# Kernel optimization log

Measured on AMD Instinct MI355X. Metric: run time of the kernel, lower is better.

Reference implementation:

```python
"""Two-layer hybrid decoder trunk with parallel gated token mixers.

Each layer does the following:
  h = RMSNorm(x)
  one combined input projection h @ w_in, whose columns are partitioned into
    [GDN q|k|v (3*1024), GDN output gate z (1024), GDN decay logits a (8), GDN beta logits b (8),
     RG-LRU input x (1024), RG-LRU gelu-gate y (1024), merge gate GDN (2048), merge gate LRU (2048)]
  branch A: gated DeltaNet (width-4 causal depthwise conv + SiLU on q/k/v, L2-normalised q/k,
            per-head decay g = -exp(A_log)*softplus(a+dt_bias), beta = sigmoid(b), chunked delta rule,
            per-head RMSNorm gated by SiLU(z)) -> 1024 wide
  branch B: Griffin recurrent block (width-4 causal depthwise conv, RG-LRU with block-diagonal gates,
            associative scan over positions, multiplied by GeLU(y)) -> 1024 wide
  each branch is projected to D_MODEL, merged by per-channel sigmoid gates from h, then one output projection
  x = x + merged @ w_out
  x = x + relu(RMSNorm(x) @ w_up)^2 @ w_down
Final RMSNorm.

Input x: (BATCH, SEQ, D_MODEL) float32. Output: (BATCH, SEQ, D_MODEL).
"""
import jax, jax.numpy as jnp
from jax import lax
import numpy as np

D_MODEL = 2048
BATCH = 4
SEQ = 4096
DEPTH = 2

GDN_HEADS = 8
GDN_HEAD_DIM = 128
GDN_WIDTH = GDN_HEADS * GDN_HEAD_DIM
GDN_CHUNK = 64
CONV_WIDTH = 4
LRU_WIDTH = 1024
LRU_BLOCKS = 8
LRU_BLOCK_DIM = LRU_WIDTH // LRU_BLOCKS
LRU_C = 8.0
D_FF = 4 * D_MODEL
N_BRANCHES = 2
RMS_EPS = 1e-6
L2_EPS = 1e-6

SPLIT_SIZES = (3 * GDN_WIDTH, GDN_WIDTH, GDN_HEADS, GDN_HEADS, LRU_WIDTH, LRU_WIDTH, D_MODEL, D_MODEL)
IN_COLS = 3 * GDN_WIDTH + GDN_WIDTH + 2 * GDN_HEADS + 2 * LRU_WIDTH + N_BRANCHES * D_MODEL


def rms_norm(x, gain):
    xf = x.astype(jnp.float32)
    y = xf * lax.rsqrt(jnp.mean(xf * xf, axis=-1, keepdims=True) + RMS_EPS)
    return (y * gain.astype(jnp.float32)).astype(x.dtype)


def l2_normalize(x):
    return x * lax.rsqrt(jnp.sum(x * x, axis=-1, keepdims=True) + L2_EPS)


def causal_depthwise_conv(x, w):
    width = w.shape[0]
    seq = x.shape[1]
    xp = jnp.pad(x, ((0, 0), (width - 1, 0), (0, 0)))
    y = xp[:, 0:seq, :] * w[0]
    for j in range(1, width):
        y = y + xp[:, j:j + seq, :] * w[j]
    return y


def gated_delta_rule_chunked(q, k, v, g, beta):
    """Chunked gated delta rule.
    S_t = exp(g_t) S_{t-1} (I - beta_t k_t k_t^T) + beta_t k_t v_t^T ;  o_t = S_t^T q_t
    q, k: (B, H, S, dk) L2-normalised; v: (B, H, S, dv); g: (B, H, S) log-decay <= 0; beta: (B, H, S).
    Returns (B, H, S, dv)."""
    bsz, heads, seq, dk = q.shape
    dv = v.shape[-1]
    c = GDN_CHUNK
    n = seq // c
    q = q * (dk ** -0.5)

    def chunks(t):
        return t.reshape((bsz, heads, n, c) + t.shape[3:])

    q, k, v, g, beta = chunks(q), chunks(k), chunks(v), chunks(g), chunks(beta)
    g = jnp.cumsum(g, axis=-1)
    k_beta = k * beta[..., None]
    v_beta = v * beta[..., None]
    causal = jnp.tril(jnp.ones((c, c), dtype=bool))
    strict = jnp.tril(jnp.ones((c, c), dtype=bool), -1)
    diff = g[..., :, None] - g[..., None, :]
    decay = jnp.where(causal, jnp.exp(jnp.where(causal, diff, 0.0)), 0.0)
    lower = jnp.where(strict, jnp.einsum('bhnid,bhnjd->bhnij', k_beta, k) * decay, 0.0)
    eye = jnp.eye(c, dtype=q.dtype)
    t_inv = lax.linalg.triangular_solve(eye + lower, jnp.broadcast_to(eye, lower.shape),
                                        left_side=True, lower=True, unit_diagonal=True)
    u = jnp.einsum('bhnij,bhnjv->bhniv', t_inv, v_beta)
    w = jnp.einsum('bhnij,bhnjk->bhnik', t_inv, k_beta * jnp.exp(g)[..., None])
    qk = jnp.where(causal, jnp.einsum('bhnid,bhnjd->bhnij', q, k) * decay, 0.0)
    q_dec = q * jnp.exp(g)[..., None]
    g_last = g[..., -1]
    k_dec = k * jnp.exp(g_last[..., None] - g)[..., None]

    xs = (jnp.moveaxis(u, 2, 0), jnp.moveaxis(w, 2, 0), jnp.moveaxis(qk, 2, 0),
          jnp.moveaxis(q_dec, 2, 0), jnp.moveaxis(k_dec, 2, 0), jnp.moveaxis(g_last, 2, 0))

    def step(state, inp):
        u_n, w_n, qk_n, qd_n, kd_n, gl_n = inp
        v_new = u_n - jnp.einsum('bhck,bhkv->bhcv', w_n, state)
        out = (jnp.einsum('bhck,bhkv->bhcv', qd_n, state)
               + jnp.einsum('bhij,bhjv->bhiv', qk_n, v_new))
        state = state * jnp.exp(gl_n)[..., None, None] + jnp.einsum('bhck,bhcv->bhkv', kd_n, v_new)
        return state, out

    state0 = jnp.zeros((bsz, heads, dk, dv), dtype=q.dtype)
    _, out = lax.scan(step, state0, xs)
    return jnp.moveaxis(out, 0, 2).reshape(bsz, heads, seq, dv)


def gated_deltanet_branch(qkv, z, a, b, conv_w, a_log, dt_bias, norm_gain):
    bsz, seq, _ = qkv.shape
    f32 = jnp.float32
    qkv = jax.nn.silu(causal_depthwise_conv(qkv, conv_w))
    q, k, v = jnp.split(qkv, 3, axis=-1)

    def to_heads(t):
        return t.reshape(bsz, seq, GDN_HEADS, GDN_HEAD_DIM).transpose(0, 2, 1, 3).astype(f32)

    q = l2_normalize(to_heads(q))
    k = l2_normalize(to_heads(k))
    v = to_heads(v)
    g = -jnp.exp(a_log.astype(f32)) * jax.nn.softplus(a.astype(f32) + dt_bias.astype(f32))
    beta = jax.nn.sigmoid(b.astype(f32))
    o = gated_delta_rule_chunked(q, k, v, g.transpose(0, 2, 1), beta.transpose(0, 2, 1))
    o = rms_norm(o.transpose(0, 2, 1, 3), norm_gain)
    o = o.astype(z.dtype) * jax.nn.silu(z).reshape(bsz, seq, GDN_HEADS, GDN_HEAD_DIM)
    return o.reshape(bsz, seq, GDN_WIDTH)


def rglru_branch(xb, yb, conv_w, conv_b, w_gate_a, b_gate_a, w_gate_x, b_gate_x, lam):
    bsz, seq, _ = xb.shape
    f32 = jnp.float32
    xc = causal_depthwise_conv(xb, conv_w) + conv_b
    xh = xc.reshape(bsz, seq, LRU_BLOCKS, LRU_BLOCK_DIM)
    r = jax.nn.sigmoid(jnp.einsum('bsni,nij->bsnj', xh, w_gate_a).reshape(bsz, seq, LRU_WIDTH) + b_gate_a)
    i = jax.nn.sigmoid(jnp.einsum('bsni,nij->bsnj', xh, w_gate_x).reshape(bsz, seq, LRU_WIDTH) + b_gate_x)
    log_a = -LRU_C * r.astype(f32) * jax.nn.softplus(-lam.astype(f32))
    a = jnp.exp(log_a)
    bterm = jnp.sqrt(-jnp.expm1(2.0 * log_a)) * (i * xc).astype(f32)

    def combine(left, right):
        a_l, b_l = left
        a_r, b_r = right
        return a_l * a_r, a_r * b_l + b_r

    _, h = lax.associative_scan(combine, (a, bterm), axis=1)
    return h.astype(xb.dtype) * jax.nn.gelu(yb)


def hybrid_layer(x, attn_norm, w_in, gdn_conv_w, gdn_a_log, gdn_dt_bias, gdn_norm,
                 lru_conv_w, lru_conv_b, lru_w_a, lru_b_a, lru_w_x, lru_b_x, lru_lambda,
                 w_branch_gdn, w_branch_lru, w_out, mlp_norm, w_up, w_down):
    h = rms_norm(x, attn_norm)
    proj = h @ w_in
    offsets = []
    acc = 0
    for s in SPLIT_SIZES[:-1]:
        acc += s
        offsets.append(acc)
    qkv, z, a, b, xb, yb, gate_gdn, gate_lru = jnp.split(proj, offsets, axis=-1)
    o_gdn = gated_deltanet_branch(qkv, z, a, b, gdn_conv_w, gdn_a_log, gdn_dt_bias, gdn_norm)
    o_lru = rglru_branch(xb, yb, lru_conv_w, lru_conv_b, lru_w_a, lru_b_a, lru_w_x, lru_b_x, lru_lambda)
    merged = (jax.nn.sigmoid(gate_gdn) * (o_gdn @ w_branch_gdn)
              + jax.nn.sigmoid(gate_lru) * (o_lru @ w_branch_lru))
    x = x + merged @ w_out
    h = rms_norm(x, mlp_norm)
    x = x + jnp.square(jax.nn.relu(h @ w_up)) @ w_down
    return x


def setup_inputs(seed: int = 0) -> dict:
    key = jax.random.key(seed)
    ks = jax.random.split(key, 24)
    f32 = jnp.float32
    d, l = D_MODEL, DEPTH

    def normal(k, shape, scale):
        return jax.random.normal(k, shape, f32) * scale

    def gain(k, shape):
        return 1.0 + 0.02 * jax.random.normal(k, shape, f32)

    x = normal(ks[0], (BATCH, SEQ, d), 1.0)
    attn_norm = gain(ks[1], (l, d))
    w_in = normal(ks[2], (l, d, IN_COLS), d ** -0.5)
    gdn_conv_w = normal(ks[3], (l, CONV_WIDTH, 3 * GDN_WIDTH), CONV_WIDTH ** -0.5)
    gdn_a_log = jnp.log(jax.random.uniform(ks[4], (l, GDN_HEADS), f32, 1.0, 16.0))
    dt = jnp.exp(jax.random.uniform(ks[5], (l, GDN_HEADS), f32, np.log(1e-3), np.log(1e-1)))
    gdn_dt_bias = dt + jnp.log(-jnp.expm1(-dt))
    gdn_norm = gain(ks[6], (l, GDN_HEAD_DIM))
    lru_conv_w = normal(ks[7], (l, CONV_WIDTH, LRU_WIDTH), CONV_WIDTH ** -0.5)
    lru_conv_b = normal(ks[8], (l, LRU_WIDTH), 0.01)
    lru_w_a = normal(ks[9], (l, LRU_BLOCKS, LRU_BLOCK_DIM, LRU_BLOCK_DIM), LRU_BLOCK_DIM ** -0.5)
    lru_b_a = normal(ks[10], (l, LRU_WIDTH), 0.01)
    lru_w_x = normal(ks[11], (l, LRU_BLOCKS, LRU_BLOCK_DIM, LRU_BLOCK_DIM), LRU_BLOCK_DIM ** -0.5)
    lru_b_x = normal(ks[12], (l, LRU_WIDTH), 0.01)
    a0 = jax.random.uniform(ks[13], (l, LRU_WIDTH), f32, 0.9, 0.999)
    s0 = a0 ** (1.0 / LRU_C)
    lru_lambda = jnp.log(s0) - jnp.log1p(-s0)
    w_branch_gdn = normal(ks[14], (l, GDN_WIDTH, d), GDN_WIDTH ** -0.5)
    w_branch_lru = normal(ks[15], (l, LRU_WIDTH, d), LRU_WIDTH ** -0.5)
    w_out = normal(ks[16], (l, d, d), d ** -0.5)
    mlp_norm = gain(ks[17], (l, d))
    w_up = normal(ks[18], (l, d, D_FF), d ** -0.5)
    w_down = normal(ks[19], (l, D_FF, d), D_FF ** -0.5)
    final_norm = gain(ks[20], (d,))
    return {'x': x, 'attn_norm': attn_norm, 'w_in': w_in, 'gdn_conv_w': gdn_conv_w,
            'gdn_a_log': gdn_a_log, 'gdn_dt_bias': gdn_dt_bias, 'gdn_norm': gdn_norm,
            'lru_conv_w': lru_conv_w, 'lru_conv_b': lru_conv_b, 'lru_w_a': lru_w_a, 'lru_b_a': lru_b_a,
            'lru_w_x': lru_w_x, 'lru_b_x': lru_b_x, 'lru_lambda': lru_lambda,
            'w_branch_gdn': w_branch_gdn, 'w_branch_lru': w_branch_lru, 'w_out': w_out,
            'mlp_norm': mlp_norm, 'w_up': w_up, 'w_down': w_down, 'final_norm': final_norm}


def reference(x, attn_norm, w_in, gdn_conv_w, gdn_a_log, gdn_dt_bias, gdn_norm,
              lru_conv_w, lru_conv_b, lru_w_a, lru_b_a, lru_w_x, lru_b_x, lru_lambda,
              w_branch_gdn, w_branch_lru, w_out, mlp_norm, w_up, w_down, final_norm):
    for layer in range(DEPTH):
        x = hybrid_layer(x, attn_norm[layer], w_in[layer], gdn_conv_w[layer], gdn_a_log[layer],
                         gdn_dt_bias[layer], gdn_norm[layer], lru_conv_w[layer], lru_conv_b[layer],
                         lru_w_a[layer], lru_b_a[layer], lru_w_x[layer], lru_b_x[layer], lru_lambda[layer],
                         w_branch_gdn[layer], w_branch_lru[layer], w_out[layer], mlp_norm[layer],
                         w_up[layer], w_down[layer])
    return rms_norm(x, final_norm)
```

## Files before the change

kernel.hip:

```cpp
#include <hip/hip_runtime.h>
#include <hip/hip_cooperative_groups.h>
#include <cstdio>
#include <cstdint>
namespace cg = cooperative_groups;

#ifndef PHMASK
#define PHMASK 0xFFFF
#endif
#ifndef REPMASK
#define REPMASK 0
#endif
#ifndef REPSEL
#define REPSEL 0
#endif
#define NREP(x) ((REPSEL == (x)) ? 2 : 1)
#ifndef ONE_LAUNCH
#define ONE_LAUNCH 1
#endif

#define LAS __attribute__((address_space(3)))
typedef unsigned short bf16_t;
typedef short bf16x8 __attribute__((ext_vector_type(8)));
typedef float f32x4 __attribute__((ext_vector_type(4)));
typedef float f32x2 __attribute__((ext_vector_type(2)));
// ... 45 lines not shown
#define XCD_BAR_WORDS 3456
#define XB_SPIN_CAP (1u << 18)

__device__ __forceinline__ unsigned xb_ld(unsigned* p)              { return __hip_atomic_load(p, __ATOMIC_RELAXED, __HIP_MEMORY_SCOPE_AGENT); }
__device__ __forceinline__ unsigned xb_add(unsigned* p, unsigned v) { return __hip_atomic_fetch_add(p, v, __ATOMIC_RELAXED, __HIP_MEMORY_SCOPE_AGENT); }
__device__ __forceinline__ unsigned xb_xcc_id() { return (unsigned)__builtin_amdgcn_s_getreg((3 << 11) | 20) & 0xFu; }
#define XB_SPIN(cond, bar) do { unsigned _sp = 0; while (cond) { __builtin_amdgcn_s_sleep(1); \
    if ((++_sp & 255u) == 0u) { if (xb_ld(&(bar)[XB_TMO])) break; if (_sp > XB_SPIN_CAP) { atomicAdd(&(bar)[XB_TMO], 1u); break; } } } } while (0)

struct XcdBarrier {
    unsigned* bar; unsigned x;
    volatile LAS unsigned* st;
};

__device__ __forceinline__ XcdBarrier xcd_barrier_post(unsigned* bar, volatile LAS unsigned* st) {
    XcdBarrier b; b.bar = bar; b.x = xb_xcc_id(); b.st = st;
    if (threadIdx.x == 0) (void)xb_add(&bar[XB_XCNT(b.x)], 1u);
    return b;
}
__device__ __forceinline__ void xcd_barrier_complete(unsigned* bar, unsigned x, unsigned& nloc, unsigned& nx) {
    const unsigned G = gridDim.x * gridDim.y * gridDim.z;
    unsigned sum, cnt, mine, sp = 0u;
    for (;;) {
        sum = 0u; cnt = 0u; mine = 0u;
#pragma unroll
        for (unsigned j = 0; j < 16; ++j) { const unsigned c = xb_ld(&bar[XB_XCNT(j)]); sum += c; cnt += (c > 0u) ? 1u : 0u; mine = (j == x) ? c : mine; }
        if (sum == G) break;
        __builtin_amdgcn_s_sleep(1);
        if ((++sp & 255u) == 0u) { if (xb_ld(&bar[XB_TMO])) break; if (sp > XB_SPIN_CAP) { atomicAdd(&bar[XB_TMO], 1u); break; } }
    }
    nloc = mine > 0u ? mine : 1u; nx = cnt > 0u ? cnt : 1u;
}

__device__ __forceinline__ void xcd_barrier(const XcdBarrier& b) {
    asm volatile("s_waitcnt vmcnt(0)" ::: "memory");
    __syncthreads();
    if (threadIdx.x == 0) {
        unsigned* bar = b.bar;
        __builtin_amdgcn_s_waitcnt(0);
        unsigned nloc = b.st[0], nx = b.st[1];
        if (nloc == 0u) { xcd_barrier_complete(bar, b.x, nloc, nx); b.st[0] = nloc; b.st[1] = nx; }
        const unsigned old = xb_add(&bar[XB_XSUB(b.x)], 1u);
        const unsigned gen = old / nloc;
        if (old + 1u == (gen + 1u) * nloc) {
            __builtin_amdgcn_fence(__ATOMIC_RELEASE, "agent");
            asm volatile("s_waitcnt vmcnt(0)" ::: "memory");
            const unsigned og = xb_add(&bar[XB_TOP], 1u);
            const unsigned tg = og / nx;
            if (og + 1u == (tg + 1u) * nx) xb_add(&bar[XB_TOPGEN], 1u);
            else XB_SPIN(xb_ld(&bar[XB_TOPGEN]) == tg, bar);
            __builtin_amdgcn_fence(__ATOMIC_ACQUIRE, "agent");
            xb_add(&bar[XB_XGEN(b.x)], 1u);
            asm volatile("s_waitcnt vmcnt(0)" ::: "memory");
        } else {
            XB_SPIN(xb_ld(&bar[XB_XGEN(b.x)]) == gen, bar);
            __builtin_amdgcn_fence(__ATOMIC_ACQUIRE, "agent");
            asm volatile("s_waitcnt vmcnt(0)" ::: "memory");
        }
    }
    __syncthreads();
}


namespace pg8 {
constexpr int BM = 256, BK = 64, HALF = 128, HTB = HALF * BK * 2, STAGE_BYTES = 8 * HTB, NXCD = 8, WGM = 8;
__host__ __device__ __forceinline__ int lds_byte(int r, int c) { const int st = (r >> 4) * 2 + (c >> 5), rr = r & 15, cc = c & 31, ob = rr * 64 + cc * 2; return st * 1024 + (ob ^ (((ob >> 9) & 1) << 5)); }
__host__ __device__ __forceinline__ void stage_rc(int b, int& R, int& C) { const int st = b / 1024, sb = b % 1024, swz = sb ^ (((sb >> 9) & 1) << 5); R = (st >> 1) * 16 + swz / 64; C = (st & 1) * 32 + (swz % 64) / 2; }
__host__ __device__ __forceinline__ int perm32(int rho) { const int n = rho >> 4, i = rho & 15; return 8 * (i >> 2) + 4 * n + (i & 3); }

struct Unit { int pm, pn; };
struct Gemm { const bf16_t* A; const bf16_t* Bt; int M, N, K; };

struct StaticOrder {
    int nM, nN, nwg, G, c;
    __host__ __device__ void init(int M, int N, int G_, int c_) { nM = M / BM; nN = N / BM; nwg = nM * nN; G = G_; c = c_; }
    __host__ __device__ bool next(int i, Unit& u) const {
        const long L = (long)i * G + c; if (L >= nwg) return false;
        int wgid = (int)L; { const int q = nwg / NXCD, r = nwg % NXCD, xcd = wgid % NXCD, off = wgid / NXCD; wgid = (xcd < r ? xcd * (q + 1) : r * (q + 1) + (xcd - r) * q) + off; }
        const int nig = WGM * nN, gid = wgid / nig, fm = gid * WGM, gsz = (nM - fm) < WGM ? (nM - fm) : WGM;
        u.pm = fm + ((wgid % nig) % gsz); u.pn = (wgid % nig) / gsz; return true;
    }
    __device__ __forceinline__ void a_ready(const Unit&) const {}
    __device__ __forceinline__ void done(const Unit&) const {}
};

template <class Epi, class Sched, bool ALIGN_EPI = false, bool SP2 = false>
__device__ __forceinline__ void gemm_phase(LAS unsigned char* lds, const Gemm g, const Sched& S, const Epi& E, const int tid_) {
    const int tid = tid_, wid = __builtin_amdgcn_readfirstlane(tid >> 6), lane = tid & 63, wr = wid >> 2, wc = wid & 3, fr = lane & 15, fq = lane >> 4;
    const int K = g.K, nt = K / BK;
    unsigned voffA[2], voffB[2];
#pragma unroll
    for (int i = 0; i < 2; ++i) { int R, C; stage_rc(tid * 16 + i * 8192, R, C); const int Rb = Epi::PERM ? ((R & ~31) + perm32(R & 31)) : R;
        voffA[i] = (unsigned)(R * K + C) * 2u; voffB[i] = (unsigned)(Rb * K + C) * 2u; }
    const size_t kstep = (size_t)(BK * 2);
    const size_t hstep = (size_t)HALF * K * 2;
    const size_t tstep = 2 * hstep;
    const unsigned ldsw = (unsigned)wid * 1024u;
    const int aoff = lds_byte(wr * 64 + fr, fq * 8), boff = lds_byte(wc * 32 + fr, fq * 8);
#define PG8_SA(b, h) (((b) * 2 + (h)) * HTB)
#define PG8_SB(b, h) ((4 + (b) * 2 + (h)) * HTB)
#define PG8_STAGE(bufoff, gbase, voff) do { _Pragma("unroll") for (int _i = 0; _i < 2; ++_i) \
        __builtin_amdgcn_global_load_lds((const unsigned*)((const char*)(gbase) + (voff)[_i]), (LAS unsigned*)(lds + (bufoff) + ldsw + _i * 8192), 16, 0, 0); } while (0)
#define PG8_LDA(dst, b, h) do { _Pragma("unroll") for (int m = 0; m < 4; ++m) _Pragma("unroll") for (int k = 0; k < 2; ++k) dst[m][k] = *(const LAS bf16x8*)(lds + PG8_SA(b, h) + aoff + m * 2048 + k * 1024); } while (0)
#define PG8_LDB(dst, b, h) do { _Pragma("unroll") for (int n = 0; n < 2; ++n) _Pragma("unroll") for (int k = 0; k < 2; ++k) dst[n][k] = *(const LAS bf16x8*)(lds + PG8_SB(b, h) + boff + n * 2048 + k * 1024); } while (0)
#define PG8_MMA(ai, bj, At, Bt) do { __builtin_amdgcn_s_setprio(1); _Pragma("unroll") for (int m = 0; m < 4; ++m) _Pragma("unroll") for (int n = 0; n < 2; ++n) _Pragma("unroll") for (int k = 0; k < 2; ++k) \
        acc[ai][bj][m][n] = __builtin_amdgcn_mfma_f32_16x16x32_bf16(Bt[n][k], At[m][k], acc[ai][bj][m][n], 0, 0, 0); __builtin_amdgcn_s_setprio(0); } while (0)
#define PG8_WAIT_V(n) asm volatile("s_waitcnt vmcnt(" #n ")" ::: "memory")
#define PG8_WAIT_L(n) asm volatile("s_waitcnt lgkmcnt(" #n ")" ::: "memory")
#define PG8_BAR __builtin_amdgcn_s_barrier()
#define PG8_SCHED __builtin_amdgcn_sched_barrier(0)
    Unit cur, nxt; int ui = 0;
    if (!S.next(0, cur)) return;
    f32x4 acc[2][2][4][2];
#pragma unroll
    for (int a = 0; a < 2; ++a)
#pragma unroll
        for (int b = 0; b < 2; ++b)
#pragma unroll
            for (int m = 0; m < 4; ++m)
#pragma unroll
                for (int n = 0; n < 2; ++n) acc[a][b][m][n] = (f32x4){0.f, 0.f, 0.f, 0.f};
    bf16x8 At[4][2], B0[2][2], B1[2][2];
    const char* cA = (const char*)g.A + (size_t)cur.pm * tstep; const char* cB = (const char*)g.Bt + (size_t)cur.pn * tstep;
    S.a_ready(cur);
    if constexpr (SP2) {
        PG8_STAGE(PG8_SB(0, 0), cB, voffB); PG8_STAGE(PG8_SB(0, 1), cB + hstep, voffB); PG8_STAGE(PG8_SA(0, 0), cA, voffA); PG8_STAGE(PG8_SA(0, 1), cA + hstep, voffA);
        if (wr == 1) PG8_BAR;
        PG8_WAIT_V(2); PG8_BAR;
        PG8_STAGE(PG8_SB(1, 0), cB + kstep, voffB); PG8_STAGE(PG8_SA(1, 0), cA + kstep, voffA); PG8_STAGE(PG8_SB(1, 1), cB + hstep + kstep, voffB);
        PG8_WAIT_V(6); PG8_BAR;
    } else {
        PG8_STAGE(PG8_SB(0, 0), cB, voffB); PG8_STAGE(PG8_SA(0, 0), cA, voffA); PG8_STAGE(PG8_SB(0, 1), cB + hstep, voffB); PG8_STAGE(PG8_SA(0, 1), cA + hstep, voffA);
        if (wr == 1) PG8_BAR;
        PG8_WAIT_V(4); PG8_BAR;
        PG8_STAGE(PG8_SB(1, 0), cB + kstep, voffB); PG8_STAGE(PG8_SA(1, 0), cA + kstep, voffA); PG8_STAGE(PG8_SB(1, 1), cB + hstep + kstep, voffB);
        PG8_WAIT_V(6); PG8_BAR;
    }
    for (;;) {
        const bool has_next = S.next(ui + 1, nxt);
        const char* nA = has_next ? (const char*)g.A + (size_t)nxt.pm * tstep : cA; const char* nB = has_next ? (const char*)g.Bt + (size_t)nxt.pn * tstep : cB;
        for (int t = 0; t < nt; t += 2) {
            const bool last = (t == nt - 2);
            const char* a1 = cA + (size_t)(t + 1) * kstep;
            const char* a2 = last ? nA : cA + (size_t)(t + 2) * kstep; const char* b2 = last ? nB : cB + (size_t)(t + 2) * kstep;
            const char* a3 = a2 + kstep; const char* b3 = b2 + kstep;
            if (last && has_next) S.a_ready(nxt);
            if constexpr (SP2) {
            PG8_LDB(B0, 0, 0); PG8_LDB(B1, 0, 1); PG8_SCHED; PG8_LDA(At, 0, 0); PG8_STAGE(PG8_SA(1, 1), a1 + hstep, voffA);
            PG8_WAIT_V(8); PG8_WAIT_L(0); PG8_BAR; PG8_MMA(0, 0, At, B0); PG8_MMA(0, 1, At, B1); PG8_BAR; PG8_SCHED;
            PG8_LDA(At, 0, 1); PG8_STAGE(PG8_SB(0, 0), b2, voffB); PG8_STAGE(PG8_SB(0, 1), b2 + hstep, voffB); PG8_STAGE(PG8_SA(0, 0), a2, voffA);
            PG8_WAIT_V(8); PG8_WAIT_L(0); PG8_BAR; PG8_MMA(1, 0, At, B0); PG8_MMA(1, 1, At, B1); PG8_BAR; PG8_SCHED;
            PG8_LDB(B0, 1, 0); PG8_LDB(B1, 1, 1); PG8_SCHED; PG8_LDA(At, 1, 0); PG8_STAGE(PG8_SA(0, 1), a2 + hstep, voffA);
            PG8_WAIT_V(8); PG8_WAIT_L(0); PG8_BAR; PG8_MMA(0, 0, At, B0); PG8_MMA(0, 1, At, B1); PG8_BAR; PG8_SCHED;
            PG8_LDA(At, 1, 1); PG8_STAGE(PG8_SB(1, 0), b3, voffB); PG8_STAGE(PG8_SB(1, 1), b3 + hstep, voffB); PG8_STAGE(PG8_SA(1, 0), a3, voffA);
            PG8_WAIT_V(8); PG8_WAIT_L(0); PG8_BAR; PG8_MMA(1, 0, At, B0); PG8_MMA(1, 1, At, B1); PG8_BAR; PG8_SCHED;
            } else {
            PG8_LDB(B0, 0, 0); PG8_SCHED; PG8_LDA(At, 0, 0); PG8_STAGE(PG8_SA(1, 1), a1 + hstep, voffA);
            PG8_WAIT_L(8); PG8_BAR; PG8_WAIT_L(0); PG8_MMA(0, 0, At, B0); PG8_BAR; PG8_SCHED;
            PG8_LDB(B1, 0, 1); PG8_STAGE(PG8_SB(0, 0), b2, voffB);
            PG8_BAR; PG8_WAIT_L(0); PG8_MMA(0, 1, At, B1); PG8_BAR;
            PG8_LDA(At, 0, 1); PG8_STAGE(PG8_SA(0, 0), a2, voffA);
            PG8_BAR; PG8_WAIT_L(0); PG8_MMA(1, 0, At, B0); PG8_BAR; PG8_SCHED;
            PG8_STAGE(PG8_SB(0, 1), b2 + hstep, voffB);
            PG8_WAIT_V(6); PG8_BAR; PG8_MMA(1, 1, At, B1); PG8_BAR;
            PG8_LDB(B0, 1, 0); PG8_SCHED; PG8_LDA(At, 1, 0); PG8_STAGE(PG8_SA(0, 1), a2 + hstep, voffA);
            PG8_WAIT_L(8); PG8_BAR; PG8_WAIT_L(0); PG8_MMA(0, 0, At, B0); PG8_BAR; PG8_SCHED;
// ... 19 lines not shown
        cur = nxt; cA = nA; cB = nB; ++ui;
        if constexpr (ALIGN_EPI) { if (wr == 1) PG8_BAR; }
    }
    PG8_WAIT_V(0);
    if constexpr (!ALIGN_EPI) { if (wr == 0) PG8_BAR; }
    PG8_BAR;
#undef PG8_SA
#undef PG8_SB
#undef PG8_STAGE
#undef PG8_LDA
#undef PG8_LDB
#undef PG8_MMA
#undef PG8_WAIT_V
#undef PG8_WAIT_L
#undef PG8_BAR
#undef PG8_SCHED
}
}

constexpr int T_ = 16384, D_ = 2048, SEQ_ = 4096, NPROJ = 10240, INC = 10256, DFF = 8192;
constexpr size_t MiB = (size_t)1 << 20;
constexpr size_t WS_G = 0;
constexpr size_t WS_BETA = MiB / 2;
constexpr size_t WS_AGGA = 1 * MiB;
constexpr size_t WS_AGGB = 2 * MiB;
__device__ __forceinline__ size_t WS_LWA_(int l) { return l ? 144 * MiB : 3 * MiB; }
__device__ __forceinline__ size_t WS_LWX_(int l) { return l ? 144 * MiB + 512 * 1024 : 3 * MiB + 512 * 1024; }
__device__ __forceinline__ size_t WS_WOUT_(int l) { return l ? 128 * MiB : 8 * MiB; }
__device__ __forceinline__ size_t WS_WBG_(int l) { return l ? 136 * MiB : 16 * MiB; }
__device__ __forceinline__ size_t WS_WBL_(int l) { return l ? 140 * MiB : 20 * MiB; }
__device__ __forceinline__ size_t WS_WIN_(int l) { return l ? 88 * MiB : 536 * MiB; }
constexpr size_t WS_CTL = 5 * MiB;
constexpr size_t WS_EGL = 4 * MiB;
constexpr size_t WS_H = 152 * MiB;
constexpr size_t WS_U = 152 * MiB, WS_W = 184 * MiB, WS_MG = 152 * MiB;
constexpr size_t WS_QKV = 216 * MiB;
constexpr size_t WS_Z = 312 * MiB;
constexpr size_t WS_XB = 344 * MiB;
constexpr size_t WS_YB = 376 * MiB;
constexpr size_t WS_SG = 408 * MiB;
constexpr size_t WS_ORAW = 280 * MiB;
constexpr size_t WS_OG = 216 * MiB, WS_OL = 248 * MiB;
constexpr size_t WS_UF = 216 * MiB;
constexpr size_t WS_QD = 536 * MiB, WS_KDT = 568 * MiB, WS_QK = 600 * MiB;
constexpr size_t WS_WUP = 24 * MiB, WS_WDN = 56 * MiB;
constexpr size_t WS_END = 616 * MiB;
constexpr int LDS_BYTES = 131072 + 4096;

struct Args { const float* in[21]; float* out; unsigned char* ws; int ph_lo, ph_hi; };
typedef const __attribute__((address_space(4))) Args* KA;

struct EpiProj {
    static constexpr bool PERM = true;
    unsigned char* ws;
    __device__ __forceinline__ void operator()(const f32x4 (&acc)[2][2][4][2], const pg8::Unit& u, int wr, int wc, int fr, int fq) const {
        const int pn = u.pn; bf16_t* base; int ldc, colt; bool sig = false;
        if (pn < 12) { base = (bf16_t*)(ws + WS_QKV); ldc = 3072; colt = pn * 256; }
        else if (pn < 16) { base = (bf16_t*)(ws + WS_Z); ldc = 1024; colt = (pn - 12) * 256; }
        else if (pn < 20) { base = (bf16_t*)(ws + WS_XB); ldc = 1024; colt = (pn - 16) * 256; }
        else if (pn < 24) { base = (bf16_t*)(ws + WS_YB); ldc = 1024; colt = (pn - 20) * 256; }
        else { base = (bf16_t*)(ws + WS_SG); ldc = 4096; colt = (pn - 24) * 256; sig = true; }
        const int row0 = u.pm * 256 + wr * 64 + fr, col0 = colt + wc * 32 + 8 * fq;
#pragma unroll
        for (int ai = 0; ai < 2; ++ai)
#pragma unroll
            for (int m = 0; m < 4; ++m) { bf16_t* rowp = base + (size_t)(row0 + ai * 128 + m * 16) * ldc + col0;
#pragma unroll
                for (int bj = 0; bj < 2; ++bj) { f32x4 v0 = acc[ai][bj][m][0], v1 = acc[ai][bj][m][1];
                    if (sig) {
#pragma unroll
                        for (int j = 0; j < 4; ++j) { v0[j] = sigmoidf_(v0[j]); v1[j] = sigmoidf_(v1[j]); } }
                    u32x4 w; w.x = cvt_pk_bf16(v0[0], v0[1]); w.y = cvt_pk_bf16(v0[2], v0[3]); w.z = cvt_pk_bf16(v1[0], v1[1]); w.w = cvt_pk_bf16(v1[2], v1[3]);
                    *(u32x4*)(rowp + bj * 128) = w; } }
    }
};
struct EpiNull { static constexpr bool PERM = true; float* o;
    __device__ __forceinline__ void operator()(const f32x4 (&acc)[2][2][4][2], const pg8::Unit& u, int wr, int wc, int fr, int fq) const { if (acc[0][0][0][0][0] == 12345.678f) o[0] = 1.f; } };
struct EpiGate {
    static constexpr bool PERM = true;
    const bf16_t* sg; bf16_t* mg; int add;
    __device__ __forceinline__ void operator()(const f32x4 (&acc)[2][2][4][2], const pg8::Unit& u, int wr, int wc, int fr, int fq) const {
        const int row0 = u.pm * 256 + wr * 64 + fr, col0 = u.pn * 256 + wc * 32 + 8 * fq;
#pragma unroll
        for (int ai = 0; ai < 2; ++ai) {
            u32x4 gwv[4][2], pwv[4][2];
#pragma unroll
            for (int m = 0; m < 4; ++m) { const size_t r = (size_t)(row0 + ai * 128 + m * 16);
#pragma unroll
                for (int bj = 0; bj < 2; ++bj) { gwv[m][bj] = *(const u32x4*)(sg + r * 4096 + col0 + bj * 128);
                    pwv[m][bj] = add ? *(const u32x4*)(mg + r * 2048 + col0 + bj * 128) : (u32x4){0u, 0u, 0u, 0u}; } }
            asm volatile("" ::: "memory");
#pragma unroll
            for (int m = 0; m < 4; ++m) { const size_t r = (size_t)(row0 + ai * 128 + m * 16);
#pragma unroll
                for (int bj = 0; bj < 2; ++bj) {
                    float gf[8], pf[8], of[8]; unpack8(gwv[m][bj], gf); unpack8(pwv[m][bj], pf);
                    const f32x4 v0 = acc[ai][bj][m][0], v1 = acc[ai][bj][m][1];
#pragma unroll
                    for (int j = 0; j < 4; ++j) { of[j] = gf[j] * v0[j] + pf[j]; of[4 + j] = gf[4 + j] * v1[j] + pf[4 + j]; }
                    *(u32x4*)(mg + r * 2048 + col0 + bj * 128) = pack8(of); } }
            asm volatile("" ::: "memory");
        }
    }
};
struct EpiRes {
    static constexpr bool PERM = false;
    const float* res; float* out;
    __device__ __forceinline__ void operator()(const f32x4 (&acc)[2][2][4][2], const pg8::Unit& u, int wr, int wc, int fr, int fq) const {
        const int row0 = u.pm * 256 + wr * 64 + fr, col0 = u.pn * 256 + wc * 32 + 4 * fq;
#pragma unroll
        for (int ai = 0; ai < 2; ++ai) {
            f32x4 r[4][2][2];
#pragma unroll
            for (int m = 0; m < 4; ++m) { const size_t off = (size_t)(row0 + ai * 128 + m * 16) * 2048 + col0;
#pragma unroll
                for (int bj = 0; bj < 2; ++bj)
#pragma unroll
                    for (int n = 0; n < 2; ++n) r[m][bj][n] = *(const f32x4*)(res + off + bj * 128 + n * 16); }
            asm volatile("" ::: "memory");
#pragma unroll
            for (int m = 0; m < 4; ++m) { const size_t off = (size_t)(row0 + ai * 128 + m * 16) * 2048 + col0;
#pragma unroll
                for (int bj = 0; bj < 2; ++bj)
#pragma unroll
                    for (int n = 0; n < 2; ++n) *(f32x4*)(out + off + bj * 128 + n * 16) = r[m][bj][n] + acc[ai][bj][m][n]; }
            asm volatile("" ::: "memory");
        }
    }
};
struct EpiRelu2 {
    static constexpr bool PERM = true;
    bf16_t* O;
    __device__ __forceinline__ void operator()(const f32x4 (&acc)[2][2][4][2], const pg8::Unit& u, int wr, int wc, int fr, int fq) const {
        const int row0 = u.pm * 256 + wr * 64 + fr, col0 = u.pn * 256 + wc * 32 + 8 * fq;
#pragma unroll
        for (int ai = 0; ai < 2; ++ai)
#pragma unroll
            for (int m = 0; m < 4; ++m) { bf16_t* rowp = O + (size_t)(row0 + ai * 128 + m * 16) * DFF + col0;
#pragma unroll
                for (int bj = 0; bj < 2; ++bj) { f32x4 v0 = acc[ai][bj][m][0], v1 = acc[ai][bj][m][1];
#pragma unroll
                    for (int j = 0; j < 4; ++j) { const float a = fmaxf(v0[j], 0.f), b = fmaxf(v1[j], 0.f); v0[j] = a * a; v1[j] = b * b; }
                    u32x4 w; w.x = cvt_pk_bf16(v0[0], v0[1]); w.y = cvt_pk_bf16(v0[2], v0[3]); w.z = cvt_pk_bf16(v1[0], v1[1]); w.w = cvt_pk_bf16(v1[2], v1[3]);
                    *(u32x4*)(rowp + bj * 128) = w; } }
    }
};

__device__ __forceinline__ void transpose_tile(const float* src, size_t ldw, bf16_t* dst, size_t ldk, float* scr, int lane) {
    f32x4 v[8];
#pragma unroll
    for (int i = 0; i < 8; ++i) v[i] = __builtin_nontemporal_load((const f32x4*)(src + (size_t)((lane >> 3) + 8 * i) * ldw + 4 * (lane & 7)));
#pragma unroll
    for (int i = 0; i < 8; ++i) *(f32x4*)(scr + ((lane >> 3) + 8 * i) * 32 + (((lane & 7) ^ i) << 2)) = v[i];
    LDS_WAIT();
    const int c = lane & 7;
#pragma unroll
    for (int j = 0; j < 4; ++j) { const int n = (lane >> 3) + 8 * j; const float* s = scr + (8 * c) * 32 + ((((n >> 2) ^ c) << 2) | (n & 3));
        u32x4 o; o.x = cvt_pk_bf16(s[0 * 32], s[1 * 32]); o.y = cvt_pk_bf16(s[2 * 32], s[3 * 32]); o.z = cvt_pk_bf16(s[4 * 32], s[5 * 32]); o.w = cvt_pk_bf16(s[6 * 32], s[7 * 32]);
        *(u32x4*)(dst + (size_t)n * ldk + 8 * c) = o; }
    LDS_WAIT();
}
__device__ __forceinline__ void transpose_item(const float* W, int K, int N, bf16_t* WT, int item, float* scr, int lane) {
    const int nblk = N / 32, kb = item / nblk, nb = item % nblk;
    transpose_tile(W + (size_t)(64 * kb) * N + 32 * nb, (size_t)N, WT + (size_t)(32 * nb) * K + 64 * kb, (size_t)K, scr, lane);
}

__device__ __forceinline__ void phase_a(KA a, int layer, const float* xin, unsigned char* lds, const int tid_, const int bid_) {
    const int tid = tid_, lane = tid & 63, wave = tid >> 6;
    const int gw = bid_ * 8 + wave, NGW = gridDim.x * 8;
    unsigned char* ws = a->ws;
    float* scr = (float*)(lds + wave * 16384);
    const float* w_in = a->in[2] + (size_t)layer * D_ * INC;
    {
        constexpr int I_IN = 32 * 320, I_OUT = 32 * 64, I_BR = 16 * 64, I_L = 64;
        constexpr int NIT = I_IN + I_OUT + 2 * I_BR + 2 * I_L;
        for (int it = gw; it < NIT; it += NGW) {
            int r = it; const float* sp; bf16_t* dp; size_t ldw, ldk;
            if (r < I_IN) { const int kb = r / 320, nb = r % 320; const int sc = 32 * nb + (nb >= 128 ? 16 : 0);
                sp = w_in + (size_t)(64 * kb) * INC + sc; ldw = INC; dp = (bf16_t*)(ws + WS_WIN_(layer)) + (size_t)(32 * nb) * D_ + 64 * kb; ldk = D_; }
            else { r -= I_IN; const float* W; bf16_t* WT; int K, N;
                if (r < I_OUT) { W = a->in[16] + (size_t)layer * D_ * D_; K = D_; N = D_; WT = (bf16_t*)(ws + WS_WOUT_(layer)); }
                else { r -= I_OUT;
                    if (r < I_BR) { W = a->in[14] + (size_t)layer * 1024 * D_; K = 1024; N = D_; WT = (bf16_t*)(ws + WS_WBG_(layer)); }
                    else { r -= I_BR;
                        if (r < I_BR) { W = a->in[15] + (size_t)layer * 1024 * D_; K = 1024; N = D_; WT = (bf16_t*)(ws + WS_WBL_(layer)); }
                        else { r -= I_BR; K = 128; N = 128;
                            if (r < I_L) { const int n = r >> 3; W = a->in[9] + (size_t)(layer * 8 + n) * 16384; WT = (bf16_t*)(ws + WS_LWA_(layer)) + n * 16384; r &= 7; }
                            else { r -= I_L; const int n = r >> 3; W = a->in[11] + (size_t)(layer * 8 + n) * 16384; WT = (bf16_t*)(ws + WS_LWX_(layer)) + n * 16384; r &= 7; } } } }
                const int nblk = N / 32, kb = r / nblk, nb = r % nblk;
                sp = W + (size_t)(64 * kb) * N + 32 * nb; ldw = N; dp = WT + (size_t)(32 * nb) * K + 64 * kb; ldk = K; }
            transpose_tile(sp, ldw, dp, ldk, scr, lane);
            asm volatile("" ::: "memory");
        }
    }
    __syncthreads();
    bf16_t* WlT = (bf16_t*)lds;
    for (int idx = tid; idx < D_ * 16; idx += 512) { const int k = idx >> 4, j = idx & 15; WlT[j * 2056 + k] = bf16_1(w_in[(size_t)k * INC + 4096 + j]); }
    __syncthreads();
    const float* gain = a->in[1] + (size_t)layer * D_;
    f32x4 gn[8];
#pragma unroll
    for (int j = 0; j < 8; ++j) gn[j] = ((const f32x4*)gain)[64 * j + lane];
    const int fr = lane & 15, fq = lane >> 4;
    const float a_log = a->in[4][layer * 8 + (fr & 7)], dtb = a->in[5][layer * 8 + (fr & 7)];
    bf16_t* H = (bf16_t*)(ws + WS_H);
    float* G = (float*)(ws + WS_G); float* BETA = (float*)(ws + WS_BETA);
    for (int grp = gw; grp < T_ / 8; grp += NGW) {
        const int row0 = grp * 8;
        for (int r8 = 0; r8 < 8; ++r8) {
            const int m = row0 + r8;
            const f32x4* xr = (const f32x4*)(xin + (size_t)m * D_) + lane;
            f32x4 v[8]; float ss = 0.f;
#pragma unroll
            for (int j = 0; j < 8; ++j) { v[j] = xr[64 * j]; ss += (v[j].x * v[j].x + v[j].y * v[j].y) + (v[j].z * v[j].z + v[j].w * v[j].w); }
            ss = wave_sum(ss);
            const float rstd = rsqrtf(ss * (1.0f / D_) + 1e-6f);
            u32x2* o8 = (u32x2*)(H + (size_t)m * D_) + lane;
#pragma unroll
            for (int j = 0; j < 8; ++j) { v[j] = v[j] * rstd * gn[j]; u32x2 w; w.x = cvt_pk_bf16(v[j].x, v[j].y); w.y = cvt_pk_bf16(v[j].z, v[j].w); o8[64 * j] = w; }
        }
        asm volatile("s_waitcnt vmcnt(0)" ::: "memory");
        f32x4 acc = (f32x4){0.f, 0.f, 0.f, 0.f};
        const bf16_t* arow = H + (size_t)(row0 + (fr & 7)) * D_ + 8 * fq;
#pragma unroll 4
        for (int kb = 0; kb < 8; ++kb) {
            bf16x8 A[8];
#pragma unroll
            for (int q = 0; q < 8; ++q) A[q] = *(const bf16x8*)(arow + 32 * (kb * 8 + q));
#pragma unroll
            for (int q = 0; q < 8; ++q) acc = __builtin_amdgcn_mfma_f32_16x16x32_bf16(A[q], *(const bf16x8*)(WlT + fr * 2056 + 32 * (kb * 8 + q) + 8 * fq), acc, 0, 0, 0);
        }
        if (fq < 2) {
#pragma unroll
            for (int j = 0; j < 4; ++j) { const int m = row0 + 4 * fq + j;
                if (fr < 8) G[(size_t)m * 8 + fr] = -expf(a_log) * softplusf_(acc[j] + dtb);
                else BETA[(size_t)m * 8 + (fr - 8)] = sigmoidf_(acc[j]); }
        }
    }
}

__device__ __forceinline__ void phase_g(KA a, int layer, const float* x1, unsigned char* lds, const int tid_, const int bid_) {
// ... 348 lines not shown
            for (int q = 0; q < 4; ++q) { const f32x4 b4 = *(const f32x4*)(lcw + 4 * 128 + 16 * sub + 4 * q); xc[4 * q] = b4.x; xc[4 * q + 1] = b4.y; xc[4 * q + 2] = b4.z; xc[4 * q + 3] = b4.w; }
#pragma unroll
            for (int j = 0; j < 4; ++j) {
                const float vm = (s - 3 + j >= 0) ? 1.0f : 0.0f;
                float x[16]; unpack8(xr[j][0], x); unpack8(xr[j][1], x + 8);
#pragma unroll
                for (int q = 0; q < 4; ++q) { const f32x4 w4 = *(const f32x4*)(lcw + j * 128 + 16 * sub + 4 * q) * vm; xc[4 * q] += w4.x * x[4 * q]; xc[4 * q + 1] += w4.y * x[4 * q + 1]; xc[4 * q + 2] += w4.z * x[4 * q + 2]; xc[4 * q + 3] += w4.w * x[4 * q + 3]; }
            }
#pragma unroll
            for (int q = 0; q < 4; ++q) *(f32x4*)(XCF + tl * 132 + 16 * sub + 4 * q) = (f32x4){xc[4 * q], xc[4 * q + 1], xc[4 * q + 2], xc[4 * q + 3]};
            *(u32x4*)(XCB + tl * 136 + 16 * sub) = pack8(xc); *(u32x4*)(XCB + tl * 136 + 16 * sub + 8) = pack8(xc + 8);
            if (P3) { CP[((tid >> 7) * 128 + (tid & 127)) * 2] = Ap; CP[((tid >> 7) * 128 + (tid & 127)) * 2 + 1] = Bp; }
        }
        __syncthreads();
        {
            f32x4 accA[4], accX[4];
#pragma unroll
            for (int tile = 0; tile < 4; ++tile) { accA[tile] = (f32x4){0.f, 0.f, 0.f, 0.f}; accX[tile] = (f32x4){0.f, 0.f, 0.f, 0.f};
#pragma unroll
                for (int ks = 0; ks < 4; ++ks) { const bf16x8 A = *(const bf16x8*)(XCB + (tile * 16 + fr) * 136 + ks * 32 + fq * 8);
                    accA[tile] = __builtin_amdgcn_mfma_f32_16x16x32_bf16(A, Ba[ks], accA[tile], 0, 0, 0);
                    accX[tile] = __builtin_amdgcn_mfma_f32_16x16x32_bf16(A, Bx[ks], accX[tile], 0, 0, 0); } }
            const int chl = 16 * wave + fr;
#pragma unroll
            for (int tile = 0; tile < 4; ++tile)
#pragma unroll
                for (int j = 0; j < 4; ++j) { const int tok = tile * 16 + fq * 4 + j;
                    const float r = sigmoidf_(accA[tile][j] + ba), ig = sigmoidf_(accX[tile][j] + bx);
                    const float la = -8.0f * r * spl; const float av = __expf(la);
                    const float bt = __builtin_sqrtf(fmaxf(1.0f - av * av, 0.f)) * ig * XCF[tok * 132 + chl];
                    AL[tok * 132 + chl] = av; XCF[tok * 132 + chl] = bt; }
        }
        __syncthreads();
        {
            const int chl = tid & 127, seg = tid >> 7, t0 = seg * 16;
            float av[16], bv[16];
#pragma unroll
            for (int t = 0; t < 16; ++t) { av[t] = AL[(t0 + t) * 132 + chl]; bv[t] = XCF[(t0 + t) * 132 + chl]; }
            float hl = 0.f, Pl = 1.f;
#pragma unroll
            for (int t = 0; t < 16; ++t) { hl = av[t] * hl + bv[t]; Pl *= av[t]; }
            SEG[(seg * 128 + chl) * 2] = Pl; SEG[(seg * 128 + chl) * 2 + 1] = hl;
            __syncthreads();
            if (P3) {
                float h = 0.f;
#pragma unroll
                for (int part = 0; part < 4; ++part) h = CP[(part * 128 + chl) * 2] * h + CP[(part * 128 + chl) * 2 + 1];
#pragma unroll
                for (int s2 = 0; s2 < 3; ++s2) { if (s2 < seg) h = SEG[(s2 * 128 + chl) * 2] * h + SEG[(s2 * 128 + chl) * 2 + 1]; }
#pragma unroll
                for (int t = 0; t < 16; ++t) { h = av[t] * h + bv[t]; XCF[(t0 + t) * 132 + chl] = h; }
            } else if (tid < 128) {
                float h = 0.f, P = 1.f;
#pragma unroll
                for (int s2 = 0; s2 < 4; ++s2) { const float Ps = SEG[(s2 * 128 + tid) * 2], hs = SEG[(s2 * 128 + tid) * 2 + 1]; h = Ps * h + hs; P *= Ps; }
                AGGA[(size_t)c * 1024 + n * 128 + tid] = P; AGGB[(size_t)c * 1024 + n * 128 + tid] = h;
            }
        }
        __syncthreads();
        if (P3) {
            float y[16], o[16]; unpack8(yr0, y); unpack8(yr1, y + 8);
#pragma unroll
            for (int e = 0; e < 16; ++e) o[e] = XCF[tl * 132 + 16 * sub + e] * gelu_tanh(y[e]);
            bf16_t* dst = (bf16_t*)(ws + WS_OL) + (size_t)tg * 1024 + ch0;
            *(u32x4*)dst = pack8(o); *(u32x4*)(dst + 8) = pack8(o + 8);
            {
                float go[16], zf[16]; unpack8(go0, go); unpack8(go1, go + 8); unpack8(gz0, zf); unpack8(gz1, zf + 8);
                float ms = 0.f;
#pragma unroll
                for (int e = 0; e < 16; ++e) ms += go[e] * go[e];
                ms += __shfl_xor(ms, 1); ms += __shfl_xor(ms, 2); ms += __shfl_xor(ms, 4);
                const float rn = rsqrtf(ms * (1.0f / 128.0f) + 1e-6f);
                const float* ngp = a->in[6] + layer * 128 + 16 * sub;
#pragma unroll
                for (int e = 0; e < 16; ++e) go[e] = go[e] * rn * ngp[e] * siluf_(zf[e]);
                bf16_t* gd = (bf16_t*)(ws + WS_OG) + (size_t)tg * 1024 + ch0;
                *(u32x4*)gd = pack8(go); *(u32x4*)(gd + 8) = pack8(go + 8);
            }
            __syncthreads();
        }
    }
}

constexpr int NPH = 21;
__global__ void __launch_bounds__(512, 2) mega(Args a_) {
    extern __shared__ __attribute__((aligned(16))) unsigned char lds[];
    LAS unsigned char* lds3 = (LAS unsigned char*)lds;
    KA ap = (KA)__builtin_amdgcn_kernarg_segment_ptr();
    const int ph_hi = ap->ph_hi;
    volatile LAS unsigned* xb_st = (volatile LAS unsigned*)(lds3 + (LDS_BYTES - 16));
    if (threadIdx.x == 0) { xb_st[0] = 0u; xb_st[1] = 0u; }
    __syncthreads();
    XcdBarrier xbar = xcd_barrier_post((unsigned*)(ap->ws + WS_CTL) + 64, xb_st);
    for (int ph = ap->ph_lo; ph < ph_hi; ++ph) {
        const int layer = ph / 10, k = ph % 10;
        KA a = ap; asm volatile("" : "+s"(a));
        int tid = threadIdx.x; asm volatile("" : "+v"(tid));
        int bid = blockIdx.x; asm volatile("" : "+s"(bid));
        unsigned char* ws = a->ws;
        const float* xin = layer == 0 ? a->in[0] : a->out;
        if (ph == 20) { if (PHMASK & 512) phase_final(a, a->out, tid, bid); }
        else if (k == 0) { for (int rp = 0; rp < NREP(6); ++rp) { phase_a(a, layer, xin, lds, tid, bid); __syncthreads(); } }
        else if (k == 1) { if (PHMASK & 2) {
            pg8::Gemm g{(const bf16_t*)(ws + WS_H), (const bf16_t*)(ws + WS_WIN_(layer)), T_, NPROJ, D_}; pg8::StaticOrder S; S.init(T_, NPROJ, gridDim.x, bid);
            EpiProj E{ws};
            pg8::gemm_phase<EpiProj, pg8::StaticOrder, true, true>(lds3, g, S, E, tid); }
        }
        else if (k == 2) {
            for (int rp = 0; rp < NREP(1); ++rp) { gdn_prep(a, layer, lds, tid, bid); }
            for (int rp = 0; rp < NREP(2); ++rp) lru_pass<false>(a, layer, lds, tid, bid);
        }
        else if (k == 3) { for (int rp = 0; rp < NREP(3); ++rp) { gdn_scan(a, layer, lds, tid, bid); __syncthreads(); } }
        else if (k == 4) {
            for (int rp = 0; rp < NREP(5); ++rp) lru_pass<true>(a, layer, lds, tid, bid);
        }
        else if (k == 5) { if (PHMASK & 64) {
            { pg8::Gemm g{(const bf16_t*)(ws + WS_OG), (const bf16_t*)(ws + WS_WBG_(layer)), T_, D_, 1024}; pg8::StaticOrder S; S.init(T_, D_, gridDim.x, bid);
              EpiGate E{(const bf16_t*)(ws + WS_SG), (bf16_t*)(ws + WS_MG), 0};
              pg8::gemm_phase<EpiGate, pg8::StaticOrder, true, true>(lds3, g, S, E, tid); }
            __syncthreads();
            { pg8::Gemm g{(const bf16_t*)(ws + WS_OL), (const bf16_t*)(ws + WS_WBL_(layer)), T_, D_, 1024}; pg8::StaticOrder S; S.init(T_, D_, gridDim.x, bid);
              EpiGate E{(const bf16_t*)(ws + WS_SG) + 2048, (bf16_t*)(ws + WS_MG), 1};
              pg8::gemm_phase<EpiGate, pg8::StaticOrder, true, true>(lds3, g, S, E, tid); } }
        }
        else if (k == 6) { if (PHMASK & 128) {
            pg8::Gemm g{(const bf16_t*)(ws + WS_MG), (const bf16_t*)(ws + WS_WOUT_(layer)), T_, D_, D_}; pg8::StaticOrder S; S.init(T_, D_, gridDim.x, bid);
            EpiRes E{xin, a->out};
            pg8::gemm_phase<EpiRes, pg8::StaticOrder, true, true>(lds3, g, S, E, tid); }
        }
        else if (k == 7) { for (int rp = 0; rp < NREP(7); ++rp) { phase_g(a, layer, a->out, lds, tid, bid); __syncthreads(); } }
        else if (k == 8) { if (PHMASK & 1024) {
            pg8::Gemm g{(const bf16_t*)(ws + WS_H), (const bf16_t*)(ws + WS_WUP), T_, DFF, D_}; pg8::StaticOrder S; S.init(T_, DFF, gridDim.x, bid);
            EpiRelu2 E{(bf16_t*)(ws + WS_UF)};
            pg8::gemm_phase<EpiRelu2, pg8::StaticOrder, true, true>(lds3, g, S, E, tid); }
        }
        else { if (PHMASK & 2048) {
            pg8::Gemm g{(const bf16_t*)(ws + WS_UF), (const bf16_t*)(ws + WS_WDN), T_, D_, DFF}; pg8::StaticOrder S; S.init(T_, D_, gridDim.x, bid);
            EpiRes E{a->out, a->out};
            pg8::gemm_phase<EpiRes, pg8::StaticOrder, true, true>(lds3, g, S, E, tid); }
        }
        if (ph + 1 < ph_hi) { if (ap->ph_hi < 0) cg::this_grid().sync();
            xcd_barrier(xbar); }
    }
}

extern "C" void kernel_launch(void* const* d_in, const int* in_sizes, int n_in, void* d_out, int out_size, void* d_ws, size_t ws_size, hipStream_t stream) {
    static int grid = 0;
    if (grid == 0) {
        if (n_in != 21 || ws_size < WS_END) { fprintf(stderr, "kernel_launch: unexpected n_in %d / ws_size %zu (need %zu)\n", n_in, ws_size, (size_t)WS_END); grid = -1; return; }
        int dev = 0, cus = 0, per_cu = 0;
        hipGetDevice(&dev); hipDeviceGetAttribute(&cus, hipDeviceAttributeMultiprocessorCount, dev);
        hipFuncSetAttribute((const void*)mega, hipFuncAttributeMaxDynamicSharedMemorySize, LDS_BYTES);
        if (hipOccupancyMaxActiveBlocksPerMultiprocessor(&per_cu, (const void*)mega, 512, LDS_BYTES) != hipSuccess || per_cu < 1) per_cu = 1;
        (void)hipGetLastError();
        grid = cus * per_cu;
    }
    if (grid < 0) return;
    Args a{};
    for (int i = 0; i < 21; ++i) a.in[i] = (const float*)d_in[i];
    a.out = (float*)d_out; a.ws = (unsigned char*)d_ws;
    (void)hipMemsetAsync((unsigned char*)d_ws + WS_CTL, 0, 16384, stream);
#if ONE_LAUNCH
    a.ph_lo = 0; a.ph_hi = NPH;
    void* args[] = {&a};
    hipError_t e = hipLaunchCooperativeKernel((const void*)mega, dim3(grid), dim3(512), args, LDS_BYTES, stream);
    if (e != hipSuccess) fprintf(stderr, "cooperative launch failed: %s (grid %d)\n", hipGetErrorString(e), grid);
#else
    for (int ph = 0; ph < NPH; ++ph) { a.ph_lo = ph; a.ph_hi = ph + 1; hipLaunchKernelGGL(mega, dim3(grid), dim3(512), LDS_BYTES, stream, a); }
#endif
}
```

Measured before the change: 4.779 ms.

## Split FFN GEMMs into row halves, shrink gate epilogue batches, pad transpose scratch

The FFN up and down GEMMs are split into two phases over row halves (up0, down0, up1, down1) through a new HalfOrder scheduler that offsets the M tile index. The intermediate UF tile is then reused while it is still likely resident in L2, at the cost of two extra grid barriers per layer. The gate epilogue now loads gate and previous merge values in two smaller batches instead of one, which lowers register pressure. The transpose scratch drops the XOR swizzle for a 33-float padded stride, uses plain instead of nontemporal loads, and writes scalars to LDS instead of vectors. The ffn_up and ffn_down helpers are added but never called, and the PHMASK guards on these phases are removed.

```diff
diff --git a/kernel.hip b/kernel.hip
--- a/kernel.hip
+++ b/kernel.hip
@@ -151,6 +151,11 @@
     }
     __device__ __forceinline__ void a_ready(const Unit&) const {}
     __device__ __forceinline__ void done(const Unit&) const {}
+};
+
+struct HalfOrder : StaticOrder {
+    int pm0;
+    __device__ __forceinline__ bool next(int i, Unit& u) const { const bool ok = StaticOrder::next(i, u); u.pm += pm0; return ok; }
 };
 
 template <class Epi, class Sched, bool ALIGN_EPI = false, bool SP2 = false>
@@ -336,25 +341,27 @@
     __device__ __forceinline__ void operator()(const f32x4 (&acc)[2][2][4][2], const pg8::Unit& u, int wr, int wc, int fr, int fq) const {
         const int row0 = u.pm * 256 + wr * 64 + fr, col0 = u.pn * 256 + wc * 32 + 8 * fq;
 #pragma unroll
-        for (int ai = 0; ai < 2; ++ai) {
-            u32x4 gwv[4][2], pwv[4][2];
-#pragma unroll
-            for (int m = 0; m < 4; ++m) { const size_t r = (size_t)(row0 + ai * 128 + m * 16);
-#pragma unroll
-                for (int bj = 0; bj < 2; ++bj) { gwv[m][bj] = *(const u32x4*)(sg + r * 4096 + col0 + bj * 128);
-                    pwv[m][bj] = add ? *(const u32x4*)(mg + r * 2048 + col0 + bj * 128) : (u32x4){0u, 0u, 0u, 0u}; } }
-            asm volatile("" ::: "memory");
-#pragma unroll
-            for (int m = 0; m < 4; ++m) { const size_t r = (size_t)(row0 + ai * 128 + m * 16);
-#pragma unroll
-                for (int bj = 0; bj < 2; ++bj) {
-                    float gf[8], pf[8], of[8]; unpack8(gwv[m][bj], gf); unpack8(pwv[m][bj], pf);
-                    const f32x4 v0 = acc[ai][bj][m][0], v1 = acc[ai][bj][m][1];
-#pragma unroll
-                    for (int j = 0; j < 4; ++j) { of[j] = gf[j] * v0[j] + pf[j]; of[4 + j] = gf[4 + j] * v1[j] + pf[4 + j]; }
-                    *(u32x4*)(mg + r * 2048 + col0 + bj * 128) = pack8(of); } }
-            asm volatile("" ::: "memory");
-        }
+        for (int ai = 0; ai < 2; ++ai)
+#pragma unroll
+            for (int mh = 0; mh < 2; ++mh) {
+                u32x4 gwv[2][2], pwv[2][2];
+#pragma unroll
+                for (int m2 = 0; m2 < 2; ++m2) { const size_t r = (size_t)(row0 + ai * 128 + (2 * mh + m2) * 16);
+#pragma unroll
+                    for (int bj = 0; bj < 2; ++bj) { gwv[m2][bj] = *(const u32x4*)(sg + r * 4096 + col0 + bj * 128);
+                        pwv[m2][bj] = add ? *(const u32x4*)(mg + r * 2048 + col0 + bj * 128) : (u32x4){0u, 0u, 0u, 0u}; } }
+                asm volatile("" ::: "memory");
+#pragma unroll
+                for (int m2 = 0; m2 < 2; ++m2) { const size_t r = (size_t)(row0 + ai * 128 + (2 * mh + m2) * 16);
+#pragma unroll
+                    for (int bj = 0; bj < 2; ++bj) {
+                        float gf[8], pf[8], of[8]; unpack8(gwv[m2][bj], gf); unpack8(pwv[m2][bj], pf);
+                        const f32x4 v0 = acc[ai][bj][2 * mh + m2][0], v1 = acc[ai][bj][2 * mh + m2][1];
+#pragma unroll
+                        for (int j = 0; j < 4; ++j) { of[j] = gf[j] * v0[j] + pf[j]; of[4 + j] = gf[4 + j] * v1[j] + pf[4 + j]; }
+                        *(u32x4*)(mg + r * 2048 + col0 + bj * 128) = pack8(of); } }
+                asm volatile("" ::: "memory");
+            }
     }
 };
 struct EpiRes {
@@ -403,14 +410,14 @@
 __device__ __forceinline__ void transpose_tile(const float* src, size_t ldw, bf16_t* dst, size_t ldk, float* scr, int lane) {
     f32x4 v[8];
 #pragma unroll
-    for (int i = 0; i < 8; ++i) v[i] = __builtin_nontemporal_load((const f32x4*)(src + (size_t)((lane >> 3) + 8 * i) * ldw + 4 * (lane & 7)));
-#pragma unroll
-    for (int i = 0; i < 8; ++i) *(f32x4*)(scr + ((lane >> 3) + 8 * i) * 32 + (((lane & 7) ^ i) << 2)) = v[i];
+    for (int i = 0; i < 8; ++i) v[i] = *(const f32x4*)(src + (size_t)((lane >> 3) + 8 * i) * ldw + 4 * (lane & 7));
+#pragma unroll
+    for (int i = 0; i < 8; ++i) { float* p = scr + ((lane >> 3) + 8 * i) * 33 + 4 * (lane & 7); p[0] = v[i].x; p[1] = v[i].y; p[2] = v[i].z; p[3] = v[i].w; }
     LDS_WAIT();
     const int c = lane & 7;
 #pragma unroll
-    for (int j = 0; j < 4; ++j) { const int n = (lane >> 3) + 8 * j; const float* s = scr + (8 * c) * 32 + ((((n >> 2) ^ c) << 2) | (n & 3));
-        u32x4 o; o.x = cvt_pk_bf16(s[0 * 32], s[1 * 32]); o.y = cvt_pk_bf16(s[2 * 32], s[3 * 32]); o.z = cvt_pk_bf16(s[4 * 32], s[5 * 32]); o.w = cvt_pk_bf16(s[6 * 32], s[7 * 32]);
+    for (int j = 0; j < 4; ++j) { const int n = (lane >> 3) + 8 * j; const float* s = scr + (8 * c) * 33 + n;
+        u32x4 o; o.x = cvt_pk_bf16(s[0 * 33], s[1 * 33]); o.y = cvt_pk_bf16(s[2 * 33], s[3 * 33]); o.z = cvt_pk_bf16(s[4 * 33], s[5 * 33]); o.w = cvt_pk_bf16(s[6 * 33], s[7 * 33]);
         *(u32x4*)(dst + (size_t)n * ldk + 8 * c) = o; }
     LDS_WAIT();
 }
@@ -925,7 +932,20 @@
     }
 }
 
-constexpr int NPH = 21;
+template <int HF> __device__ __forceinline__ void ffn_up(unsigned char* ws, LAS unsigned char* lds3, const int tid, const int bid) {
+    constexpr size_t r0 = (size_t)HF * 8192;
+    pg8::Gemm g{(const bf16_t*)(ws + WS_H) + r0 * D_, (const bf16_t*)(ws + WS_WUP), T_ / 2, DFF, D_}; pg8::StaticOrder S; S.init(T_ / 2, DFF, gridDim.x, bid);
+    EpiRelu2 E{(bf16_t*)(ws + WS_UF) + r0 * DFF};
+    pg8::gemm_phase<EpiRelu2, pg8::StaticOrder, true, true>(lds3, g, S, E, tid);
+}
+template <int HF> __device__ __forceinline__ void ffn_down(unsigned char* ws, float* xo, LAS unsigned char* lds3, const int tid, const int bid) {
+    constexpr size_t r0 = (size_t)HF * 8192;
+    pg8::Gemm g{(const bf16_t*)(ws + WS_UF) + r0 * DFF, (const bf16_t*)(ws + WS_WDN), T_ / 2, D_, DFF}; pg8::StaticOrder S; S.init(T_ / 2, D_, gridDim.x, bid);
+    EpiRes E{xo + r0 * D_, xo + r0 * D_};
+    pg8::gemm_phase<EpiRes, pg8::StaticOrder, true, true>(lds3, g, S, E, tid);
+}
+
+constexpr int PERL = 12, NPH = 2 * PERL + 1;
 __global__ void __launch_bounds__(512, 2) mega(Args a_) {
     extern __shared__ __attribute__((aligned(16))) unsigned char lds[];
     LAS unsigned char* lds3 = (LAS unsigned char*)lds;
@@ -936,13 +956,13 @@
     __syncthreads();
     XcdBarrier xbar = xcd_barrier_post((unsigned*)(ap->ws + WS_CTL) + 64, xb_st);
     for (int ph = ap->ph_lo; ph < ph_hi; ++ph) {
-        const int layer = ph / 10, k = ph % 10;
+        const int layer = ph / PERL, k = ph % PERL;
         KA a = ap; asm volatile("" : "+s"(a));
         int tid = threadIdx.x; asm volatile("" : "+v"(tid));
         int bid = blockIdx.x; asm volatile("" : "+s"(bid));
         unsigned char* ws = a->ws;
         const float* xin = layer == 0 ? a->in[0] : a->out;
-        if (ph == 20) { if (PHMASK & 512) phase_final(a, a->out, tid, bid); }
+        if (ph == 2 * PERL) { if (PHMASK & 512) phase_final(a, a->out, tid, bid); }
         else if (k == 0) { for (int rp = 0; rp < NREP(6); ++rp) { phase_a(a, layer, xin, lds, tid, bid); __syncthreads(); } }
         else if (k == 1) { if (PHMASK & 2) {
             pg8::Gemm g{(const bf16_t*)(ws + WS_H), (const bf16_t*)(ws + WS_WIN_(layer)), T_, NPROJ, D_}; pg8::StaticOrder S; S.init(T_, NPROJ, gridDim.x, bid);
@@ -972,15 +992,15 @@
             pg8::gemm_phase<EpiRes, pg8::StaticOrder, true, true>(lds3, g, S, E, tid); }
         }
         else if (k == 7) { for (int rp = 0; rp < NREP(7); ++rp) { phase_g(a, layer, a->out, lds, tid, bid); __syncthreads(); } }
-        else if (k == 8) { if (PHMASK & 1024) {
-            pg8::Gemm g{(const bf16_t*)(ws + WS_H), (const bf16_t*)(ws + WS_WUP), T_, DFF, D_}; pg8::StaticOrder S; S.init(T_, DFF, gridDim.x, bid);
+        else if ((k & 1) == 0) {
+            pg8::Gemm g{(const bf16_t*)(ws + WS_H), (const bf16_t*)(ws + WS_WUP), T_, DFF, D_}; pg8::HalfOrder S; S.init(T_ / 2, DFF, gridDim.x, bid); { int p0 = (ph % PERL) >= 10 ? 32 : 0; asm volatile("" : "+s"(p0)); S.pm0 = p0; }
             EpiRelu2 E{(bf16_t*)(ws + WS_UF)};
-            pg8::gemm_phase<EpiRelu2, pg8::StaticOrder, true, true>(lds3, g, S, E, tid); }
-        }
-        else { if (PHMASK & 2048) {
-            pg8::Gemm g{(const bf16_t*)(ws + WS_UF), (const bf16_t*)(ws + WS_WDN), T_, D_, DFF}; pg8::StaticOrder S; S.init(T_, D_, gridDim.x, bid);
+            pg8::gemm_phase<EpiRelu2, pg8::HalfOrder, true, true>(lds3, g, S, E, tid);
+        }
+        else {
+            pg8::Gemm g{(const bf16_t*)(ws + WS_UF), (const bf16_t*)(ws + WS_WDN), T_, D_, DFF}; pg8::HalfOrder S; S.init(T_ / 2, D_, gridDim.x, bid); { int p0 = (ph % PERL) >= 10 ? 32 : 0; asm volatile("" : "+s"(p0)); S.pm0 = p0; }
             EpiRes E{a->out, a->out};
-            pg8::gemm_phase<EpiRes, pg8::StaticOrder, true, true>(lds3, g, S, E, tid); }
+            pg8::gemm_phase<EpiRes, pg8::HalfOrder, true, true>(lds3, g, S, E, tid);
         }
         if (ph + 1 < ph_hi) { if (ap->ph_hi < 0) cg::this_grid().sync();
             xcd_barrier(xbar); }
```

New measurement: 4.738 ms. About the same (-0.9%).
